# Optimization experiments

Hardware: AMD Instinct MI355X
Metric: run time of the kernel (lower is better)

Reference implementation:

```python
"""Hybrid bidirectional encoder block (Hymba-style parallel head groups).

One layer:  h = RMSNorm(x);  [q|k|v|u] = h @ W_in  (one combined input projection)
  head group A (half the mixing width, 8 heads x 64): 2-D neighbourhood attention over the
      token grid (row = t // 64, col = t % 64), window min(8, ROWS) x 16 clamped inside the grid,
      per-head QK RMS-norm, learned per-head relative-position bias over the 2-D offset.
  head group B (other half, 4 channel groups x 128): multi-scale centred mean pooling
      (windows 2/4/8/16, cumulative-sum form, border windows average valid positions only)
      minus the token, per-group linear map, learned per-channel scale.
  x = x + concat(A, B) @ W_out;   x = x + SwiGLU(RMSNorm(x)).
Inputs: x (BATCH, SEQ, D_MODEL) float32 plus per-layer parameters stacked on a leading DEPTH axis.
Output: (BATCH, SEQ, D_MODEL).
"""
import jax, jax.numpy as jnp
from jax import lax

D_MODEL = 1024
BATCH = 16
SEQ = 4096
DEPTH = 1

GRID_W = 64
NA_WIDTH = D_MODEL // 2
NA_HEADS = 8
NA_HEAD_DIM = NA_WIDTH // NA_HEADS
WIN_ROWS_MAX = 8
WIN_COLS = 16
POOL_WIDTH = D_MODEL - NA_WIDTH
POOL_WINDOWS = (2, 4, 8, 16)
POOL_GROUPS = len(POOL_WINDOWS)
POOL_GROUP_DIM = POOL_WIDTH // POOL_GROUPS
MIX_WIDTH = NA_WIDTH + POOL_WIDTH
IN_WIDTH = 3 * NA_WIDTH + POOL_WIDTH
D_FF = -(-8 * D_MODEL // (3 * 256)) * 256
EPS = 1e-6


def rms_norm(x, g):
    xf = x.astype(jnp.float32)
    y = xf * lax.rsqrt(jnp.mean(xf * xf, axis=-1, keepdims=True) + EPS)
    return (y * g.astype(jnp.float32)).astype(x.dtype)


def neighbourhood_attention(q, k, v, rpb):
    B, T, H, Dh = q.shape
    rows = T // GRID_W
    wr = min(WIN_ROWS_MAX, rows)
    q = q.reshape(B, rows, GRID_W, H, Dh)
    k = k.reshape(B, rows, GRID_W, H, Dh)
    v = v.reshape(B, rows, GRID_W, H, Dh)
    row_start = jnp.clip(jnp.arange(rows) - wr // 2, 0, rows - wr)
    cols = jnp.arange(GRID_W)
    col_idx = jnp.clip(cols - WIN_COLS // 2, 0, GRID_W - WIN_COLS)[:, None] + jnp.arange(WIN_COLS)
    col_rel = col_idx - cols[:, None] + (WIN_COLS - 1)
    rpb_cols = rpb.astype(jnp.float32)[:, :, col_rel]
    scale = Dh ** -0.5

    def one_row(r):
        rs = row_start[r]
        kb = lax.dynamic_slice_in_dim(k, rs, wr, axis=1)
        vb = lax.dynamic_slice_in_dim(v, rs, wr, axis=1)
        kg = kb[:, :, col_idx]
        vg = vb[:, :, col_idx]
        qr = lax.dynamic_index_in_dim(q, r, axis=1, keepdims=False)
        row_rel = rs + jnp.arange(wr) - r + (WIN_ROWS_MAX - 1)
        bias = jnp.transpose(rpb_cols[:, row_rel], (0, 2, 1, 3))
        s = jnp.einsum('bqhd,bwqkhd->bhqwk', qr, kg,
                       preferred_element_type=jnp.float32) * scale + bias[None]
        p = jax.nn.softmax(s.reshape(B, H, GRID_W, wr * WIN_COLS), axis=-1)
        p = p.reshape(B, H, GRID_W, wr, WIN_COLS).astype(v.dtype)
        return jnp.einsum('bhqwk,bwqkhd->bqhd', p, vg)

    out = lax.map(one_row, jnp.arange(rows))
    return jnp.moveaxis(out, 0, 1).reshape(B, T, H * Dh)


def multiscale_pool(u, w_pool, pool_scale):
    B, T, C = u.shape
    uf = u.astype(jnp.float32)
    csum = jnp.concatenate([jnp.zeros((B, 1, C), jnp.float32), jnp.cumsum(uf, axis=1)], axis=1)
    t = jnp.arange(T)
    outs = []
    for g, w in enumerate(POOL_WINDOWS):
        sl = slice(g * POOL_GROUP_DIM, (g + 1) * POOL_GROUP_DIM)
        lo = jnp.clip(t - w // 2, 0, T)
        hi = jnp.clip(t + w // 2, 0, T)
        cg = csum[:, :, sl]
        mean = (cg[:, hi] - cg[:, lo]) / (hi - lo).astype(jnp.float32)[:, None]
        outs.append(mean - uf[:, :, sl])
    d = jnp.stack(outs, axis=2).astype(u.dtype)
    y = jnp.einsum('btgc,gcd->btgd', d, w_pool).reshape(B, T, C)
    return y * pool_scale


def setup_inputs(seed: int = 0) -> dict:
    key = jax.random.key(seed)
    ks = jax.random.split(key, 14)
    f32 = jnp.float32
    nrm = lambda k, shape, fan_in: jax.random.normal(k, shape, f32) * fan_in ** -0.5
    gain = lambda k, shape: 1.0 + 0.02 * jax.random.normal(k, shape, f32)
    return {
        "x": jax.random.normal(ks[0], (BATCH, SEQ, D_MODEL), f32),
        "norm1_g": gain(ks[1], (DEPTH, D_MODEL)),
        "w_in": nrm(ks[2], (DEPTH, D_MODEL, IN_WIDTH), D_MODEL),
        "q_norm_g": gain(ks[3], (DEPTH, NA_HEAD_DIM)),
        "k_norm_g": gain(ks[4], (DEPTH, NA_HEAD_DIM)),
        "rpb": 0.1 * jax.random.normal(ks[5], (DEPTH, NA_HEADS, 2 * WIN_ROWS_MAX - 1, 2 * WIN_COLS - 1), f32),
        "w_pool": nrm(ks[6], (DEPTH, POOL_GROUPS, POOL_GROUP_DIM, POOL_GROUP_DIM), POOL_GROUP_DIM),
        "pool_scale": gain(ks[7], (DEPTH, POOL_WIDTH)),
        "w_out": nrm(ks[8], (DEPTH, MIX_WIDTH, D_MODEL), MIX_WIDTH),
        "norm2_g": gain(ks[9], (DEPTH, D_MODEL)),
        "w_gate": nrm(ks[10], (DEPTH, D_MODEL, D_FF), D_MODEL),
        "w_up": nrm(ks[11], (DEPTH, D_MODEL, D_FF), D_MODEL),
        "w_down": nrm(ks[12], (DEPTH, D_FF, D_MODEL), D_FF),
    }


def reference(x, norm1_g, w_in, q_norm_g, k_norm_g, rpb, w_pool, pool_scale, w_out,
              norm2_g, w_gate, w_up, w_down):
    B, T, _ = x.shape
    for l in range(DEPTH):
        h = rms_norm(x, norm1_g[l])
        proj = h @ w_in[l]
        q = proj[..., :NA_WIDTH].reshape(B, T, NA_HEADS, NA_HEAD_DIM)
        k = proj[..., NA_WIDTH:2 * NA_WIDTH].reshape(B, T, NA_HEADS, NA_HEAD_DIM)
        v = proj[..., 2 * NA_WIDTH:3 * NA_WIDTH].reshape(B, T, NA_HEADS, NA_HEAD_DIM)
        u = proj[..., 3 * NA_WIDTH:]
        q = rms_norm(q, q_norm_g[l])
        k = rms_norm(k, k_norm_g[l])
        a = neighbourhood_attention(q, k, v, rpb[l])
        p = multiscale_pool(u, w_pool[l], pool_scale[l])
        x = x + jnp.concatenate([a, p], axis=-1) @ w_out[l]
        h2 = rms_norm(x, norm2_g[l])
        x = x + (jax.nn.silu(h2 @ w_gate[l]) * (h2 @ w_up[l])) @ w_down[l]
    return x
```

## Files before the change

kernel.hip:

```cpp
#include <hip/hip_runtime.h>
#include <cstdio>
#include <cstdint>

#define LAS __attribute__((address_space(3)))
#define GAS __attribute__((address_space(1)))
typedef unsigned short bf16_t;
typedef short bf16x8 __attribute__((ext_vector_type(8)));
typedef short s16x4 __attribute__((ext_vector_type(4)));
typedef float f32x4 __attribute__((ext_vector_type(4)));
typedef float f32x2 __attribute__((ext_vector_type(2)));
typedef unsigned u32x4 __attribute__((ext_vector_type(4)));
typedef unsigned u32x2 __attribute__((ext_vector_type(2)));

constexpr int BATCH = 16, SEQ = 4096, D = 1024, M = BATCH * SEQ;
constexpr int NA = 512, NHEAD = 8, HD = 64, NIN = 2048, FF = 2816, NGU = 2 * FF;
constexpr float EPS = 1e-6f;
constexpr float LOG2E = 1.4426950408889634f;

__device__ __forceinline__ unsigned cvt_pk_bf16(float lo, float hi) { unsigned r; asm volatile("v_cvt_pk_bf16_f32 %0, %1, %2" : "=v"(r) : "v"(lo), "v"(hi)); return r; }

namespace pg8 {
constexpr int BM = 256, BK = 64, HALF = 128, HTB = HALF * BK * 2, STAGE_BYTES = 8 * HTB, NXCD = 8, WGM = 8;

__host__ __device__ __forceinline__ int lds_byte(int r, int c) { const int st = (r >> 4) * 2 + (c >> 5), rr = r & 15, cc = c & 31, ob = rr * 64 + cc * 2; return st * 1024 + (ob ^ (((ob >> 9) & 1) << 5)); }
__host__ __device__ __forceinline__ void stage_rc(int b, int& R, int& C) { const int st = b / 1024, sb = b % 1024, swz = sb ^ (((sb >> 9) & 1) << 5); R = (st >> 1) * 16 + swz / 64; C = (st & 1) * 32 + (swz % 64) / 2; }
__host__ __device__ __forceinline__ int perm32(int rho) { const int n = rho >> 4, i = rho & 15; return 8 * (i >> 2) + 4 * n + (i & 3); }

struct Unit { int pm, pn; };
struct Gemm { const bf16_t* A; const bf16_t* Bt; int M, N, K; };

struct StaticOrder {
    int nM, nN, nwg, G, c;
    __host__ __device__ void init(int M_, int N_, int G_, int c_) { nM = M_ / BM; nN = N_ / BM; nwg = nM * nN; G = G_; c = c_; }
    __host__ __device__ bool next(int i, Unit& u) const {
        const long L = (long)i * G + c; if (L >= nwg) return false;
        int wgid = (int)L; { const int q = nwg / NXCD, r = nwg % NXCD, xcd = wgid % NXCD, off = wgid / NXCD; wgid = (xcd < r ? xcd * (q + 1) : r * (q + 1) + (xcd - r) * q) + off; }
        const int nig = WGM * nN, gid = wgid / nig, fm = gid * WGM, gsz = (nM - fm) < WGM ? (nM - fm) : WGM;
        u.pm = fm + ((wgid % nig) % gsz); u.pn = (wgid % nig) / gsz; return true;
    }
    __device__ __forceinline__ void a_ready(const Unit&) const {}
    __device__ __forceinline__ void done(const Unit&) const {}
};


struct EpiIn {
    static constexpr bool PERM = true, AFTER_DRAIN = false;
    bf16_t* QKVZ; const LAS float* gl;
    __device__ __forceinline__ void operator()(const f32x4 (&acc)[2][2][4][2], const Unit& u, int wr, int wc, int fr, int fq) const {
        const int kind = u.pn >> 1;
        bf16_t* base = QKVZ + (size_t)kind * ((size_t)M * NA) + (u.pn & 1) * 256 + wc * 64 + 8 * fq;
        const int row0 = u.pm * BM + wr * 64 + fr;
        if (kind < 2) {
            const LAS float* g = gl + 64 * kind + 8 * fq;
            f32x4 gv[2][2];
#pragma unroll
            for (int bj = 0; bj < 2; ++bj)
#pragma unroll
                for (int n = 0; n < 2; ++n) gv[bj][n] = *(const LAS f32x4*)(g + 32 * bj + 4 * n);
            float ss[8];
#pragma unroll
            for (int i = 0; i < 8; ++i) { const int ai = i >> 2, m = i & 3; float a = 0.f;
#pragma unroll
                for (int bj = 0; bj < 2; ++bj)
#pragma unroll
                    for (int n = 0; n < 2; ++n) { const f32x4 v = acc[ai][bj][m][n]; a += (v[0] * v[0] + v[1] * v[1]) + (v[2] * v[2] + v[3] * v[3]); }
                ss[i] = a; }
#pragma unroll
            for (int i = 0; i < 8; ++i) ss[i] += __shfl_xor(ss[i], 16);
#pragma unroll
            for (int i = 0; i < 8; ++i) ss[i] += __shfl_xor(ss[i], 32);
#pragma unroll
            for (int i = 0; i < 8; ++i) { const int ai = i >> 2, m = i & 3;
                bf16_t* rowp = base + (size_t)(row0 + ai * HALF + m * 16) * NA;
                const float r = __builtin_amdgcn_rsqf(ss[i] * (1.0f / 64.0f) + EPS);
#pragma unroll
                for (int bj = 0; bj < 2; ++bj) {
                    const f32x4 v0 = acc[ai][bj][m][0] * r * gv[bj][0], v1 = acc[ai][bj][m][1] * r * gv[bj][1];
                    u32x4 w; w.x = cvt_pk_bf16(v0[0], v0[1]); w.y = cvt_pk_bf16(v0[2], v0[3]); w.z = cvt_pk_bf16(v1[0], v1[1]); w.w = cvt_pk_bf16(v1[2], v1[3]);
                    *(u32x4*)(rowp + bj * 32) = w; }
            }
        } else {
#pragma unroll
            for (int ai = 0; ai < 2; ++ai)
#pragma unroll
                for (int m = 0; m < 4; ++m) {
                    bf16_t* rowp = base + (size_t)(row0 + ai * HALF + m * 16) * NA;
#pragma unroll
                    for (int bj = 0; bj < 2; ++bj) {
                        const f32x4 v0 = acc[ai][bj][m][0], v1 = acc[ai][bj][m][1];
                        u32x4 w; w.x = cvt_pk_bf16(v0[0], v0[1]); w.y = cvt_pk_bf16(v0[2], v0[3]); w.z = cvt_pk_bf16(v1[0], v1[1]); w.w = cvt_pk_bf16(v1[2], v1[3]);
                        *(u32x4*)(rowp + bj * 32) = w; }
                }
        }
    }
};

struct EpiOut {
    static constexpr bool PERM = true, AFTER_DRAIN = false;
    const float* x; bf16_t* XB; float* ss;
    __device__ __forceinline__ void operator()(const f32x4 (&acc)[2][2][4][2], const Unit& u, int wr, int wc, int fr, int fq) const {
        const int row0 = u.pm * BM + wr * 64 + fr, col0 = u.pn * BM + wc * 32 + 8 * fq;
        const size_t off0 = (size_t)row0 * D + col0;
        const float* __restrict__ xp = x + off0; bf16_t* __restrict__ bp = XB + off0;
        f32x4 xa[8][4]; float part[8];
#define EO_LOAD(i) do { const size_t o_ = (size_t)(((i) >> 2) * HALF + ((i) & 3) * 16) * D; \
        xa[i][0] = *(const f32x4*)(xp + o_); xa[i][1] = *(const f32x4*)(xp + o_ + 4); xa[i][2] = *(const f32x4*)(xp + o_ + HALF); xa[i][3] = *(const f32x4*)(xp + o_ + HALF + 4); } while (0)
        EO_LOAD(0); EO_LOAD(1); EO_LOAD(2); EO_LOAD(3);
        asm volatile("" ::: "memory");
#pragma unroll
        for (int i = 0; i < 8; ++i) { const int ai = i >> 2, m = i & 3; const size_t o_ = (size_t)(ai * HALF + m * 16) * D; float p = 0.f;
#pragma unroll
            for (int bj = 0; bj < 2; ++bj) {
                const f32x4 v0 = acc[ai][bj][m][0] + xa[i][2 * bj], v1 = acc[ai][bj][m][1] + xa[i][2 * bj + 1];
                u32x4 w; w.x = cvt_pk_bf16(v0[0], v0[1]); w.y = cvt_pk_bf16(v0[2], v0[3]); w.z = cvt_pk_bf16(v1[0], v1[1]); w.w = cvt_pk_bf16(v1[2], v1[3]);
                *(u32x4*)(bp + o_ + bj * HALF) = w;
                p += (v0[0] * v0[0] + v0[1] * v0[1]) + (v0[2] * v0[2] + v0[3] * v0[3]) + (v1[0] * v1[0] + v1[1] * v1[1]) + (v1[2] * v1[2] + v1[3] * v1[3]); }
            part[i] = p;
            if (i + 4 < 8) { EO_LOAD((i + 4) & 7); }
            asm volatile("" ::: "memory"); }
#undef EO_LOAD
#pragma unroll
        for (int i = 0; i < 8; ++i) part[i] += __shfl_xor(part[i], 16);
#pragma unroll
        for (int i = 0; i < 8; ++i) part[i] += __shfl_xor(part[i], 32);
        if (fq == 0) {
#pragma unroll
            for (int i = 0; i < 8; ++i) atomicAdd(ss + row0 + (i >> 2) * HALF + (i & 3) * 16, part[i]);
        }
    }
};

struct EpiGU {
    static constexpr bool PERM = true, AFTER_DRAIN = false;
    bf16_t* ACT; const float* ss;
    __device__ __forceinline__ void operator()(const f32x4 (&acc)[2][2][4][2], const Unit& u, int wr, int wc, int fr, int fq) const {
        const int row0 = u.pm * BM + wr * 64 + fr, col0 = u.pn * HALF + wc * 32 + 8 * fq;
        float sv[8];
#pragma unroll
        for (int i = 0; i < 8; ++i) sv[i] = ss[row0 + (i >> 2) * HALF + (i & 3) * 16];
// ... 136 lines not shown
        for (int a = 0; a < 2; ++a)
#pragma unroll
            for (int b = 0; b < 2; ++b)
#pragma unroll
                for (int m = 0; m < 4; ++m)
#pragma unroll
                    for (int n = 0; n < 2; ++n) acc[a][b][m][n] = (f32x4){0.f, 0.f, 0.f, 0.f};
        cur = nxt; cA = nA; cB = nB; ++ui;
        if constexpr (ALIGN_EPI) { if (wr == 1) PG8_BAR; }
    }
    PG8_WAIT_V(0);
    if constexpr (!ALIGN_EPI) { if (wr == 0) PG8_BAR; }
    PG8_BAR;
#undef PG8_SA
#undef PG8_SB
#undef PG8_STAGE
#undef PG8_LDA
#undef PG8_LDB
#undef PG8_MMA
#undef PG8_WAIT_V
#undef PG8_WAIT_L
#undef PG8_BAR
#undef PG8_SCHED
}
}

constexpr int NWAVES = 8;
#ifndef MK_N_LAUNCHES
#define MK_N_LAUNCHES 1
#endif
constexpr int N_LAUNCHES = MK_N_LAUNCHES;
constexpr int PER_PHASE = 6;
#ifndef PG8_SP2
#define PG8_SP2 true
#endif

constexpr size_t MiB = 1u << 20;
constexpr size_t WS_CTL = 0, CTL_ZERO_BYTES = 1 * MiB;
constexpr size_t WS_WIN = 2 * MiB;
constexpr size_t WS_WOUT = 6 * MiB;
constexpr size_t WS_WGU = 8 * MiB;
constexpr size_t WS_WDN = 20 * MiB;
constexpr size_t WS_XN = 32 * MiB;
constexpr size_t WS_QKVZ = 160 * MiB;
constexpr size_t WS_ACT = 416 * MiB;
constexpr size_t WS_XB = 768 * MiB;
constexpr size_t WS_END = 896 * MiB;
static_assert(WS_WGU + (size_t)NGU * D * 2 <= WS_WDN && WS_WDN + (size_t)D * FF * 2 <= WS_XN && WS_ACT + (size_t)M * FF * 2 <= WS_END, "d_ws map");
constexpr int CW_BAR = 4096;
constexpr int CW_SS = 65536;
static_assert((size_t)(CW_SS + M) * 4 <= CTL_ZERO_BYTES, "ss inside the memset region");

constexpr int RING_OFF = 0, RING_BYTES = 131072;
constexpr int LDSCTL_OFF = RING_BYTES, MISC_OFF = LDSCTL_OFF + 320;
constexpr int LDS_GAIN_OFF = LDSCTL_OFF + 512;
constexpr int LDS_BYTES = 147456;

typedef GAS unsigned gu32;
#define RLX_AGENT __ATOMIC_RELAXED, __HIP_MEMORY_SCOPE_AGENT
#define LDS_WAIT() asm volatile("s_waitcnt lgkmcnt(0)" ::: "memory")
__device__ __forceinline__ unsigned f2bf(float f) { unsigned u = __builtin_bit_cast(unsigned, f); return (u + 0x7fffu + ((u >> 16) & 1u)) >> 16; }
__device__ __forceinline__ unsigned pk2(float lo, float hi) { return f2bf(lo) | (f2bf(hi) << 16); }
__device__ __forceinline__ float bflo(unsigned w) { return __builtin_bit_cast(float, w << 16); }
__device__ __forceinline__ float bfhi(unsigned w) { return __builtin_bit_cast(float, w & 0xffff0000u); }

#define XB_TMO      128
#define XB_XCNT(j)  (256  + 64 * (j))
#define XB_XSUB(j)  (1280 + 64 * (j))
#define XB_XGEN(j)  (2304 + 64 * (j))
#define XB_TOP      3328
#define XB_TOPGEN   3392
#define XCD_BAR_WORDS 3456
#define XB_SPIN_CAP (1u << 18)

__device__ __forceinline__ unsigned xb_ld(unsigned* p)              { return __hip_atomic_load(p, __ATOMIC_RELAXED, __HIP_MEMORY_SCOPE_AGENT); }
__device__ __forceinline__ unsigned xb_add(unsigned* p, unsigned v) { return __hip_atomic_fetch_add(p, v, __ATOMIC_RELAXED, __HIP_MEMORY_SCOPE_AGENT); }
__device__ __forceinline__ unsigned xb_xcc_id() { return (unsigned)__builtin_amdgcn_s_getreg((3 << 11) | 20) & 0xFu; }
#define XB_SPIN(cond, bar) do { unsigned _sp = 0; while (cond) { __builtin_amdgcn_s_sleep(1); \
    if ((++_sp & 255u) == 0u) { if (xb_ld(&(bar)[XB_TMO])) break; if (_sp > XB_SPIN_CAP) { atomicAdd(&(bar)[XB_TMO], 1u); break; } } } } while (0)

struct XcdBarrier { unsigned* bar; unsigned x; volatile LAS unsigned* st; };

__device__ __forceinline__ XcdBarrier xcd_barrier_post(unsigned* bar, volatile LAS unsigned* st) {
    XcdBarrier b; b.bar = bar; b.x = xb_xcc_id(); b.st = st;
    if (threadIdx.x == 0) (void)xb_add(&bar[XB_XCNT(b.x)], 1u);
    return b;
}
__device__ __forceinline__ void xcd_barrier_complete(unsigned* bar, unsigned x, unsigned& nloc, unsigned& nx) {
    const unsigned G = gridDim.x * gridDim.y * gridDim.z;
    unsigned sum, cnt, mine, sp = 0u;
    for (;;) {
        sum = 0u; cnt = 0u; mine = 0u;
#pragma unroll
        for (unsigned j = 0; j < 16; ++j) { const unsigned c = xb_ld(&bar[XB_XCNT(j)]); sum += c; cnt += (c > 0u) ? 1u : 0u; mine = (j == x) ? c : mine; }
        if (sum == G) break;
        __builtin_amdgcn_s_sleep(1);
        if ((++sp & 255u) == 0u) { if (xb_ld(&bar[XB_TMO])) break; if (sp > XB_SPIN_CAP) { atomicAdd(&bar[XB_TMO], 1u); break; } }
    }
    nloc = mine > 0u ? mine : 1u; nx = cnt > 0u ? cnt : 1u;
}
__device__ __forceinline__ void xcd_barrier(const XcdBarrier& b) {
    asm volatile("s_waitcnt vmcnt(0)" ::: "memory");
    __syncthreads();
    if (threadIdx.x == 0) {
        unsigned* bar = b.bar;
        __builtin_amdgcn_s_waitcnt(0);
        unsigned nloc = b.st[0], nx = b.st[1];
        if (nloc == 0u) { xcd_barrier_complete(bar, b.x, nloc, nx); b.st[0] = nloc; b.st[1] = nx; }
        const unsigned old = xb_add(&bar[XB_XSUB(b.x)], 1u);
// ... 73 lines not shown
template <int R> __device__ __forceinline__ void rms_rows(const float* x, const f32x4 (&gg)[4], bf16_t* XN, int m0, int lane) {
    f32x4 v[R][4]; float s[R];
#pragma unroll
    for (int r = 0; r < R; ++r) { const GAS f32x4* xr = (const GAS f32x4*)(x + (size_t)(m0 + r) * D) + lane;
#pragma unroll
        for (int j = 0; j < 4; ++j) v[r][j] = xr[64 * j]; }
#pragma unroll
    for (int r = 0; r < R; ++r) { float a = 0.f;
#pragma unroll
        for (int j = 0; j < 4; ++j) a += (v[r][j].x * v[r][j].x + v[r][j].y * v[r][j].y) + (v[r][j].z * v[r][j].z + v[r][j].w * v[r][j].w);
        s[r] = a; }
#pragma unroll
    for (int o = 1; o < 64; o <<= 1) {
#pragma unroll
        for (int r = 0; r < R; ++r) s[r] += __shfl_xor(s[r], o); }
#pragma unroll
    for (int r = 0; r < R; ++r) { const float rstd = __builtin_amdgcn_rsqf(s[r] * (1.f / D) + EPS);
        GAS unsigned long long* o8 = (GAS unsigned long long*)(XN + (size_t)(m0 + r) * D) + lane;
#pragma unroll
        for (int j = 0; j < 4; ++j) o8[64 * j] = (unsigned long long)pk2(v[r][j].x * rstd * gg[j].x, v[r][j].y * rstd * gg[j].y) | ((unsigned long long)pk2(v[r][j].z * rstd * gg[j].z, v[r][j].w * rstd * gg[j].w) << 32); }
}

__device__ __forceinline__ void p0_prologue(Frame& F) {
    LAS float* scr = (LAS float*)(F.lds + RING_OFF + F.wave * 16384);
    if (F.wave >= 4) {
        const int gw = F.vcu * 4 + (F.wave - 4), NGW = F.G * 4;
        constexpr int KB = D / 64;
        constexpr int I_QKV = KB * (3 * NA / 32), I_O = KB * (D / 32), I_G = KB * (FF / 32), I_DN = (FF / 64) * (D / 32);
        constexpr int NITEMS = I_QKV + I_O + 2 * I_G + I_DN;
        for (int it = gw; it < (D / 8) * (NA / 32); it += NGW) { const int nb = it & 15, kb = it >> 4; p0_fold_item(F.w_in, F.w_pool, F.pscale, 8 * kb, 32 * nb, F.Win_t, win_drow(3 * NA + 32 * nb), F.lane); }
        for (int it = gw; it < NITEMS; it += NGW) {
            int r = it;
            if (r < I_QKV) { const int nb = r % (3 * NA / 32), kb = r / (3 * NA / 32); p0_transpose_item(F.w_in, NIN, D, 64 * kb, 32 * nb, nullptr, F.Win_t, win_drow(32 * nb), scr, F.lane); continue; } r -= I_QKV;
            if (r < I_O) { const int nb = r % (D / 32), kb = r / (D / 32); p0_transpose_item(F.w_out, D, D, 64 * kb, 32 * nb, nullptr, F.Wout_t, 32 * nb, scr, F.lane); continue; } r -= I_O;
            if (r < 2 * I_G) { const int up = r >= I_G; if (up) r -= I_G; const int nb = r % (FF / 32), kb = r / (FF / 32), n0 = 32 * nb;
                p0_transpose_item(up ? F.w_up : F.w_gate, FF, D, 64 * kb, n0, F.g2, F.Wgu_t, 256 * (n0 >> 7) + (n0 & 127) + 128 * up, scr, F.lane); continue; } r -= 2 * I_G;
            { const int nb = r % (D / 32), kb = r / (D / 32); p0_transpose_item(F.w_down, D, FF, 64 * kb, 32 * nb, nullptr, F.Wdn_t, 32 * nb, scr, F.lane); }
        }
    }
    f32x4 gg[4];
#pragma unroll
    for (int j = 0; j < 4; ++j) gg[j] = *((const f32x4*)F.g1 + F.lane + 64 * j);
    const int RPW = (M + F.G - 1) / F.G, rbeg = F.vcu * RPW, rend = (rbeg + RPW) < M ? (rbeg + RPW) : M, nb8 = (rend - rbeg) / 8;
    volatile LAS unsigned* tick = F.MISC + 16;
    for (;;) {
        unsigned t = 0; if (F.lane == 0) t = __hip_atomic_fetch_add((LAS unsigned*)tick, 1u, __ATOMIC_RELAXED, __HIP_MEMORY_SCOPE_WORKGROUP);
        t = __builtin_amdgcn_readfirstlane(t);
        if ((int)t >= nb8) break;
        rms_rows<8>(F.x, gg, F.XN, rbeg + 8 * (int)t, F.lane);
    }
    if (F.wave == 0) for (int m = rbeg + 8 * nb8; m < rend; ++m) rms_rows<1>(F.x, gg, F.XN, m, F.lane);
}

constexpr int AT_A = 0;
constexpr int AT_B = 61440;
constexpr int AT_TAB = 122880;
static_assert(AT_TAB + 15 * 64 * 4 <= RING_BYTES, "attention LDS map");
__device__ __forceinline__ int rs_of(int r) { int v = r - 4; v = v < 0 ? 0 : v; return v > 56 ? 56 : v; }

struct AttnUnit { int b, h, j, r0, krow_lo, nrows, kc0; };
__device__ __forceinline__ AttnUnit attn_decode(int un) {
    AttnUnit u; const int bh = un >> 5, rc = (un >> 2) & 7; u.j = un & 3; u.b = bh >> 3; u.h = bh & 7;
    u.r0 = 8 * rc; u.krow_lo = rs_of(u.r0); u.nrows = rs_of(u.r0 + 7) + 8 - u.krow_lo;
    u.kc0 = (u.j == 0) ? 0 : (u.j == 1) ? 8 : (u.j == 2) ? 24 : 32;
    return u;
}
__device__ __forceinline__ void glds16(const void* gsrc, unsigned lds_dst) { unsigned keep;
    asm volatile("s_mov_b32 %0, m0\n\ts_mov_b32 m0, %2\n\ts_nop 0\n\tglobal_load_lds_dwordx4 %1, off\n\ts_mov_b32 m0, %0" : "=&s"(keep) : "v"(gsrc), "s"(lds_dst) : "memory"); }
#define ATT_WAIT_BAR() do { asm volatile("s_waitcnt vmcnt(0) lgkmcnt(0)" ::: "memory"); __builtin_amdgcn_s_barrier(); asm volatile("" ::: "memory"); } while (0)
template <int KIND> __device__ __forceinline__ void attn_dma(unsigned dst, const bf16_t* src, const AttnUnit& u, int wid, int lane) {
    const int np = u.nrows * 4;
    const char* base = (const char*)(src + ((size_t)(u.b * SEQ + u.krow_lo * 64 + u.kc0)) * NA + u.h * HD);
#pragma unroll
    for (int it = 0; it < 8; ++it) {
        const int pi = it * 8 + wid;
        if (pi < np) {
            const int ts = 8 * pi + (lane >> 3), pos = ts & 31, w = ts >> 5;
            int kk, sw;
            if (KIND == 0) { kk = ((pos >> 4) & 1) * 4 + ((pos >> 2) & 3) * 8 + (pos & 3); sw = (ts >> 1) & 7; }
            else { kk = (pos & 0x13) | ((pos & 4) << 1) | ((pos & 8) >> 1); sw = ((ts >> 1) & 3) << 1; }
            const int ch = (lane & 7) ^ sw;
            const char* gp = base + (size_t)(w * 64 + kk) * (NA * 2) + ch * 16;
            glds16(gp, (unsigned)__builtin_amdgcn_readfirstlane(dst + pi * 1024));
        }
    }
}

__device__ __forceinline__ void p2_attention(Frame& F, const bf16_t* Qg, const bf16_t* Kg, const bf16_t* Vg, bf16_t* MIX) {
    const int lane = F.lane, wid = F.wave;
    LAS unsigned char* lds = F.lds;
    const unsigned lds0 = (unsigned)(size_t)F.lds;
    const int q = lane & 15, g = lane >> 4;
    constexpr int NUNITS = BATCH * NHEAD * 32;
    for (int uidx = F.vcu * 16; uidx < NUNITS; uidx += F.G * 16) {
        const int h = (uidx >> 5) & 7;
        __syncthreads();
        {   LAS float* tab = (LAS float*)(lds + AT_TAB);
            for (int i = F.tid; i < 15 * 64; i += NWAVES * 64) { const int rr = i >> 6, cc = (i & 63) - 16; tab[i] = (cc >= 0 && cc < 31) ? F.rpb[h * 465 + rr * 31 + cc] * LOG2E : 0.f; } }
        AttnUnit u = attn_decode(uidx);
        attn_dma<0>(lds0 + AT_A, Kg, u, wid, lane);
        bf16x8 qf0, qf1;
        { const bf16_t* qp = Qg + ((size_t)(u.b * SEQ + (u.r0 + wid) * 64 + 16 * u.j + q)) * NA + u.h * HD + 8 * g; qf0 = *(const bf16x8*)qp; qf1 = *(const bf16x8*)(qp + 32); }
        ATT_WAIT_BAR();
        for (int ui = 0; ui < 16; ++ui) {
            asm volatile("" : "+v"(qf0), "+v"(qf1));
            attn_dma<1>(lds0 + AT_B, Vg, u, wid, lane);
            const int r = u.r0 + wid, rs = rs_of(r), wbase = rs - u.krow_lo;
            const int cq = 16 * u.j + q;
            int cs = cq - 8; cs = cs < 0 ? 0 : cs; cs = cs > 48 ? 48 : cs;
            f32x4 sc[8][2];
            {
                const int x0 = g ^ (q >> 1);
                const LAS unsigned char* ka = lds + AT_A + wbase * 4096 + q * 128;
                const LAS unsigned char* k0p = ka + x0 * 16;
                const LAS unsigned char* k1p = ka + (x0 ^ 4) * 16;
#pragma unroll
                for (int wl = 0; wl < 8; ++wl)
#pragma unroll
                    for (int blk = 0; blk < 2; ++blk) {
                        const bf16x8 k0 = *(const LAS bf16x8*)(k0p + wl * 4096 + blk * 2048), k1 = *(const LAS bf16x8*)(k1p + wl * 4096 + blk * 2048);
                        f32x4 a = (f32x4){0.f, 0.f, 0.f, 0.f};
                        a = __builtin_amdgcn_mfma_f32_16x16x32_bf16(k0, qf0, a, 0, 0, 0);
                        a = __builtin_amdgcn_mfma_f32_16x16x32_bf16(k1, qf1, a, 0, 0, 0);
                        sc[wl][blk] = a;
                    }
            }
            const LAS float* tab = (const LAS float*)(lds + AT_TAB) + (rs - r + 7) * 64 + 16 + (u.kc0 - cq + 15) + 8 * g;
            const int voff = u.kc0 + 8 * g - cs;
            float mx = -INFINITY;
#pragma unroll
            for (int wl = 0; wl < 8; ++wl)
#pragma unroll
                for (int blk = 0; blk < 2; ++blk)
#pragma unroll
                    for (int e = 0; e < 4; ++e) {
                        const int ep = 4 * blk + e;
                        float s = sc[wl][blk][e] + tab[wl * 64 + ep];
                        s = ((unsigned)(voff + ep) < 16u) ? s : -INFINITY;
                        sc[wl][blk][e] = s; mx = fmaxf(mx, s);
                    }
            mx = fmaxf(mx, __shfl_xor(mx, 16)); mx = fmaxf(mx, __shfl_xor(mx, 32));
            float l = 0.f; u32x4 pw[8];
#pragma unroll
            for (int wl = 0; wl < 8; ++wl) {
                float p[8];
#pragma unroll
                for (int blk = 0; blk < 2; ++blk)
#pragma unroll
                    for (int e = 0; e < 4; ++e) { p[4 * blk + e] = __builtin_amdgcn_exp2f(sc[wl][blk][e] - mx); l += p[4 * blk + e]; }
                pw[wl].x = cvt_pk_bf16(p[0], p[1]); pw[wl].y = cvt_pk_bf16(p[2], p[3]); pw[wl].z = cvt_pk_bf16(p[4], p[5]); pw[wl].w = cvt_pk_bf16(p[6], p[7]);
            }
            l += __shfl_xor(l, 16); l += __shfl_xor(l, 32);
            const float il = __builtin_amdgcn_rcpf(l);
            ATT_WAIT_BAR();
            AttnUnit un = u; bf16x8 nq0 = qf0, nq1 = qf1;
            if (ui < 15) {
                un = attn_decode(uidx + ui + 1);
                attn_dma<0>(lds0 + AT_A, Kg, un, wid, lane);
                const bf16_t* qp = Qg + ((size_t)(un.b * SEQ + (un.r0 + wid) * 64 + 16 * un.j + q)) * NA + un.h * HD + 8 * g; nq0 = *(const bf16x8*)qp; nq1 = *(const bf16x8*)(qp + 32);
            }
            f32x4 o[4];
#pragma unroll
            for (int n = 0; n < 4; ++n) o[n] = (f32x4){0.f, 0.f, 0.f, 0.f};
            {
                const int qr = q >> 2, p = lane & 3;
                const int pos_lo = (g >> 1) * 16 + (g & 1) * 4 + qr, sw = ((g & 1) * 2 + (qr >> 1)) << 1;
                const LAS unsigned char* vb = lds + AT_B + (wbase * 32 + pos_lo) * 128 + (p >> 1) * 16 + (p & 1) * 8;
                const LAS unsigned char* vn[4];
#pragma unroll
                for (int n = 0; n < 4; ++n) vn[n] = vb + ((2 * n) ^ sw) * 16;
#pragma unroll
                for (int wl = 0; wl < 8; ++wl) {
                    const bf16x8 pf = __builtin_bit_cast(bf16x8, pw[wl]);
#pragma unroll
                    for (int n = 0; n < 4; ++n) {
                        const s16x4 lo = __builtin_bit_cast(s16x4, __builtin_amdgcn_ds_read_tr16_b64_v4i16((LAS s16x4*)(vn[n] + wl * 4096)));
                        const s16x4 hi = __builtin_bit_cast(s16x4, __builtin_amdgcn_ds_read_tr16_b64_v4i16((LAS s16x4*)(vn[n] + wl * 4096 + 1024)));
                        const bf16x8 vf = (bf16x8){lo[0], lo[1], lo[2], lo[3], hi[0], hi[1], hi[2], hi[3]};
                        o[n] = __builtin_amdgcn_mfma_f32_16x16x32_bf16(vf, pf, o[n], 0, 0, 0);
                    }
                }
            }
            bf16_t* op = MIX + ((size_t)(u.b * SEQ + r * 64 + cq)) * D + u.h * HD + 4 * g;
#pragma unroll
            for (int n = 0; n < 4; ++n) { u32x2 w; w.x = cvt_pk_bf16(o[n][0] * il, o[n][1] * il); w.y = cvt_pk_bf16(o[n][2] * il, o[n][3] * il); *(u32x2*)(op + 16 * n) = w; }
            ATT_WAIT_BAR();
            u = un; qf0 = nq0; qf1 = nq1;
        }
    }
}

__device__ __forceinline__ void up8(const u32x4 w, float (&v)[8]) {
    v[0] = bflo(w.x); v[1] = bfhi(w.x); v[2] = bflo(w.y); v[3] = bfhi(w.y); v[4] = bflo(w.z); v[5] = bfhi(w.z); v[6] = bflo(w.w); v[7] = bfhi(w.w);
}
__device__ __forceinline__ void pool_run(const bf16_t* __restrict__ Zg, bf16_t* __restrict__ MIX, int gw, int lane) {
    const int tb = 32 * gw, b = tb >> 12, t0 = tb & (SEQ - 1);
    const int half = 1 << (lane >> 4);
    const bf16_t* zb = Zg + (size_t)(b * SEQ) * NA + 8 * lane;
    bf16_t* ob = MIX + (size_t)(b * SEQ) * D + NA + 8 * lane;
    float S[8];
#pragma unroll
    for (int e = 0; e < 8; ++e) S[e] = 0.f;
    {   u32x4 w[16];
#pragma unroll
        for (int d = 0; d < 16; ++d) { int i = t0 + d - 8; i = i < 0 ? 0 : i; i = i > SEQ - 1 ? SEQ - 1 : i; w[d] = *(const u32x4*)(zb + (size_t)i * NA); }
#pragma unroll
        for (int d = 0; d < 16; ++d) { const int dd = d - 8, i = t0 + dd; const float mk = (dd >= -half && dd < half && i >= 0 && i < SEQ) ? 1.f : 0.f; float v[8]; up8(w[d], v);
#pragma unroll
            for (int e = 0; e < 8; ++e) S[e] += mk * v[e]; } }
    for (int c = 0; c < 4; ++c) {
        u32x4 zt[8], za[8], zs[8];
#pragma unroll
        for (int k = 0; k < 8; ++k) { const int t = t0 + 8 * c + k; int ia = t + half, is = t - half; ia = ia > SEQ - 1 ? SEQ - 1 : ia; is = is < 0 ? 0 : is;
            zt[k] = *(const u32x4*)(zb + (size_t)t * NA); za[k] = *(const u32x4*)(zb + (size_t)ia * NA); zs[k] = *(const u32x4*)(zb + (size_t)is * NA); }
#pragma unroll
        for (int k = 0; k < 8; ++k) { const int t = t0 + 8 * c + k;
            const int lo = (t - half) < 0 ? 0 : (t - half), hi = (t + half) > SEQ ? SEQ : (t + half);
            const float inv = 1.0f / (float)(hi - lo);
            float v[8]; up8(zt[k], v);
            u32x4 w;
            w.x = cvt_pk_bf16(S[0] * inv - v[0], S[1] * inv - v[1]); w.y = cvt_pk_bf16(S[2] * inv - v[2], S[3] * inv - v[3]);
            w.z = cvt_pk_bf16(S[4] * inv - v[4], S[5] * inv - v[5]); w.w = cvt_pk_bf16(S[6] * inv - v[6], S[7] * inv - v[7]);
            *(u32x4*)(ob + (size_t)t * D) = w;
            const float ma = (t + half < SEQ) ? 1.f : 0.f, ms = (t - half >= 0) ? 1.f : 0.f;
            float a[8], s[8]; up8(za[k], a); up8(zs[k], s);
#pragma unroll
            for (int e = 0; e < 8; ++e) S[e] += ma * a[e] - ms * s[e]; }
    }
}

__device__ __forceinline__ void p2_mixer(Frame& F) {
    const bf16_t* Qg = F.QKVZ; const bf16_t* Kg = F.QKVZ + (size_t)M * NA; const bf16_t* Vg = F.QKVZ + 2 * (size_t)M * NA; const bf16_t* Zg = F.QKVZ + 3 * (size_t)M * NA;
    bf16_t* MIX = F.XN;
    for (int gw = F.vcu * NWAVES + F.wave; gw < M / 32; gw += F.G * NWAVES) pool_run(Zg, MIX, gw, F.lane);
    p2_attention(F, Qg, Kg, Vg, MIX);
    __syncthreads();
}

struct Args { const float* in[13]; float* out; unsigned char* ws; int ph_lo, ph_hi, li, pad; };
__global__ void __launch_bounds__(NWAVES * 64, 2) fwd_megakernel(Args args) {
// ... 85 lines not shown
```

Measured before the change: 1.597 ms.

## Store Q/K/V head-major and widen attention units to 32 query columns

The input-projection epilogue now writes Q, K and V in a head-major (batch, head, seq, 64) layout instead of token-major with a 512-element row stride. The attention K/V DMA reads contiguous 128-byte rows from it. Each attention unit now covers 32 query columns (two 16-column blocks) over a 40-column K/V slab, instead of 16 columns over 32. This halves the unit count and cuts redundant K/V loads from overlapping windows. The cost is a larger LDS footprint (LDS size raised to 160 KiB, control block moved) and more live registers per wave, which may reduce occupancy.

```diff
diff --git a/kernel.hip b/kernel.hip
--- a/kernel.hip
+++ b/kernel.hip
@@ -48,8 +48,10 @@
     bf16_t* QKVZ; const LAS float* gl;
     __device__ __forceinline__ void operator()(const f32x4 (&acc)[2][2][4][2], const Unit& u, int wr, int wc, int fr, int fq) const {
         const int kind = u.pn >> 1;
-        bf16_t* base = QKVZ + (size_t)kind * ((size_t)M * NA) + (u.pn & 1) * 256 + wc * 64 + 8 * fq;
         const int row0 = u.pm * BM + wr * 64 + fr;
+        const int head = 4 * (u.pn & 1) + wc; const size_t rstride = kind < 3 ? HD : NA;
+        bf16_t* base = QKVZ + (size_t)kind * ((size_t)M * NA) + 8 * fq
+                     + (kind < 3 ? ((size_t)((row0 >> 12) * NHEAD + head) * SEQ + (row0 & (SEQ - 1))) * HD : (size_t)row0 * NA + head * HD);
         if (kind < 2) {
             const LAS float* g = gl + 64 * kind + 8 * fq;
             f32x4 gv[2][2];
@@ -71,7 +73,7 @@
             for (int i = 0; i < 8; ++i) ss[i] += __shfl_xor(ss[i], 32);
 #pragma unroll
             for (int i = 0; i < 8; ++i) { const int ai = i >> 2, m = i & 3;
-                bf16_t* rowp = base + (size_t)(row0 + ai * HALF + m * 16) * NA;
+                bf16_t* rowp = base + (size_t)(ai * HALF + m * 16) * rstride;
                 const float r = __builtin_amdgcn_rsqf(ss[i] * (1.0f / 64.0f) + EPS);
 #pragma unroll
                 for (int bj = 0; bj < 2; ++bj) {
@@ -84,7 +86,7 @@
             for (int ai = 0; ai < 2; ++ai)
 #pragma unroll
                 for (int m = 0; m < 4; ++m) {
-                    bf16_t* rowp = base + (size_t)(row0 + ai * HALF + m * 16) * NA;
+                    bf16_t* rowp = base + (size_t)(ai * HALF + m * 16) * rstride;
 #pragma unroll
                     for (int bj = 0; bj < 2; ++bj) {
                         const f32x4 v0 = acc[ai][bj][m][0], v1 = acc[ai][bj][m][1];
@@ -327,9 +329,9 @@
 static_assert((size_t)(CW_SS + M) * 4 <= CTL_ZERO_BYTES, "ss inside the memset region");
 
 constexpr int RING_OFF = 0, RING_BYTES = 131072;
-constexpr int LDSCTL_OFF = RING_BYTES, MISC_OFF = LDSCTL_OFF + 320;
+constexpr int LDSCTL_OFF = 157696, MISC_OFF = LDSCTL_OFF + 320;
 constexpr int LDS_GAIN_OFF = LDSCTL_OFF + 512;
-constexpr int LDS_BYTES = 147456;
+constexpr int LDS_BYTES = 163840;
 
 typedef GAS unsigned gu32;
 #define RLX_AGENT __ATOMIC_RELAXED, __HIP_MEMORY_SCOPE_AGENT
@@ -509,35 +511,33 @@
     if (F.wave == 0) for (int m = rbeg + 8 * nb8; m < rend; ++m) rms_rows<1>(F.x, gg, F.XN, m, F.lane);
 }
 
+constexpr int AT_IMG = 15 * 40 * 128;
 constexpr int AT_A = 0;
-constexpr int AT_B = 61440;
-constexpr int AT_TAB = 122880;
-static_assert(AT_TAB + 15 * 64 * 4 <= RING_BYTES, "attention LDS map");
+constexpr int AT_B = AT_IMG;
+constexpr int AT_TAB = 2 * AT_IMG;
+static_assert(AT_TAB + 15 * 64 * 4 <= LDSCTL_OFF, "attention LDS map");
 __device__ __forceinline__ int rs_of(int r) { int v = r - 4; v = v < 0 ? 0 : v; return v > 56 ? 56 : v; }
 
-struct AttnUnit { int b, h, j, r0, krow_lo, nrows, kc0; };
+struct AttnUnit { int b, h, jh, r0, krow_lo, nrows; };
 __device__ __forceinline__ AttnUnit attn_decode(int un) {
-    AttnUnit u; const int bh = un >> 5, rc = (un >> 2) & 7; u.j = un & 3; u.b = bh >> 3; u.h = bh & 7;
+    AttnUnit u; const int bh = un >> 4, rc = (un >> 1) & 7; u.jh = un & 1; u.b = bh >> 3; u.h = bh & 7;
     u.r0 = 8 * rc; u.krow_lo = rs_of(u.r0); u.nrows = rs_of(u.r0 + 7) + 8 - u.krow_lo;
-    u.kc0 = (u.j == 0) ? 0 : (u.j == 1) ? 8 : (u.j == 2) ? 24 : 32;
     return u;
 }
 __device__ __forceinline__ void glds16(const void* gsrc, unsigned lds_dst) { unsigned keep;
     asm volatile("s_mov_b32 %0, m0\n\ts_mov_b32 m0, %2\n\ts_nop 0\n\tglobal_load_lds_dwordx4 %1, off\n\ts_mov_b32 m0, %0" : "=&s"(keep) : "v"(gsrc), "s"(lds_dst) : "memory"); }
 #define ATT_WAIT_BAR() do { asm volatile("s_waitcnt vmcnt(0) lgkmcnt(0)" ::: "memory"); __builtin_amdgcn_s_barrier(); asm volatile("" ::: "memory"); } while (0)
 template <int KIND> __device__ __forceinline__ void attn_dma(unsigned dst, const bf16_t* src, const AttnUnit& u, int wid, int lane) {
-    const int np = u.nrows * 4;
-    const char* base = (const char*)(src + ((size_t)(u.b * SEQ + u.krow_lo * 64 + u.kc0)) * NA + u.h * HD);
-#pragma unroll
-    for (int it = 0; it < 8; ++it) {
+    const int np = u.nrows * 5;
+    const char* base = (const char*)(src + ((size_t)(u.b * NHEAD + u.h) * SEQ + u.krow_lo * 64 + 24 * u.jh) * HD);
+#pragma unroll
+    for (int it = 0; it < 10; ++it) {
         const int pi = it * 8 + wid;
         if (pi < np) {
-            const int ts = 8 * pi + (lane >> 3), pos = ts & 31, w = ts >> 5;
-            int kk, sw;
-            if (KIND == 0) { kk = ((pos >> 4) & 1) * 4 + ((pos >> 2) & 3) * 8 + (pos & 3); sw = (ts >> 1) & 7; }
-            else { kk = (pos & 0x13) | ((pos & 4) << 1) | ((pos & 8) >> 1); sw = ((ts >> 1) & 3) << 1; }
+            const int w = (pi * 205) >> 10, p = pi - 5 * w, c = 8 * p + (lane >> 3);
+            const int sw = (KIND == 0) ? (((c >> 1) & 1) | (((c >> 3) & 3) << 1)) : ((((c >> 1) & 1) << 1) | (((c >> 3) & 1) << 2));
             const int ch = (lane & 7) ^ sw;
-            const char* gp = base + (size_t)(w * 64 + kk) * (NA * 2) + ch * 16;
+            const char* gp = base + (w * 64 + c) * (HD * 2) + ch * 16;
             glds16(gp, (unsigned)__builtin_amdgcn_readfirstlane(dst + pi * 1024));
         }
     }
@@ -548,101 +548,115 @@
     LAS unsigned char* lds = F.lds;
     const unsigned lds0 = (unsigned)(size_t)F.lds;
     const int q = lane & 15, g = lane >> 4;
-    constexpr int NUNITS = BATCH * NHEAD * 32;
-    for (int uidx = F.vcu * 16; uidx < NUNITS; uidx += F.G * 16) {
-        const int h = (uidx >> 5) & 7;
+    constexpr int NUNITS = BATCH * NHEAD * 16, UW = 8;
+    for (int uidx = F.vcu * UW; uidx < NUNITS; uidx += F.G * UW) {
+        const int h = (uidx >> 4) & 7;
         __syncthreads();
         {   LAS float* tab = (LAS float*)(lds + AT_TAB);
             for (int i = F.tid; i < 15 * 64; i += NWAVES * 64) { const int rr = i >> 6, cc = (i & 63) - 16; tab[i] = (cc >= 0 && cc < 31) ? F.rpb[h * 465 + rr * 31 + cc] * LOG2E : 0.f; } }
         AttnUnit u = attn_decode(uidx);
         attn_dma<0>(lds0 + AT_A, Kg, u, wid, lane);
-        bf16x8 qf0, qf1;
-        { const bf16_t* qp = Qg + ((size_t)(u.b * SEQ + (u.r0 + wid) * 64 + 16 * u.j + q)) * NA + u.h * HD + 8 * g; qf0 = *(const bf16x8*)qp; qf1 = *(const bf16x8*)(qp + 32); }
+        bf16x8 qf[2][2];
+#pragma unroll
+        for (int jb = 0; jb < 2; ++jb) { const bf16_t* qp = Qg + ((size_t)(u.b * NHEAD + u.h) * SEQ + (u.r0 + wid) * 64 + 32 * u.jh + 16 * jb + q) * HD + 8 * g; qf[jb][0] = *(const bf16x8*)qp; qf[jb][1] = *(const bf16x8*)(qp + 32); }
         ATT_WAIT_BAR();
-        for (int ui = 0; ui < 16; ++ui) {
-            asm volatile("" : "+v"(qf0), "+v"(qf1));
+        for (int ui = 0; ui < UW; ++ui) {
+            asm volatile("" : "+v"(qf[0][0]), "+v"(qf[0][1]), "+v"(qf[1][0]), "+v"(qf[1][1]));
             attn_dma<1>(lds0 + AT_B, Vg, u, wid, lane);
             const int r = u.r0 + wid, rs = rs_of(r), wbase = rs - u.krow_lo;
-            const int cq = 16 * u.j + q;
-            int cs = cq - 8; cs = cs < 0 ? 0 : cs; cs = cs > 48 ? 48 : cs;
-            f32x4 sc[8][2];
-            {
-                const int x0 = g ^ (q >> 1);
-                const LAS unsigned char* ka = lds + AT_A + wbase * 4096 + q * 128;
-                const LAS unsigned char* k0p = ka + x0 * 16;
-                const LAS unsigned char* k1p = ka + (x0 ^ 4) * 16;
+            u32x4 pw[2][8]; float il[2];
+#pragma unroll
+            for (int jb = 0; jb < 2; ++jb) {
+                const int o = 8 * jb, kcol0 = 24 * u.jh + o, cq = 32 * u.jh + 16 * jb + q;
+                int cs = cq - 8; cs = cs < 0 ? 0 : cs; cs = cs > 48 ? 48 : cs;
+                f32x4 sc[8][2];
+                {
+                    const int fk = ((q >> 1) & 1) | (((jb + (q >> 2)) & 3) << 1), x0 = g ^ fk;
+                    const LAS unsigned char* ka = lds + AT_A + (wbase * 40 + o + 8 * (q >> 2) + (q & 3)) * 128;
+                    const LAS unsigned char* k0p = ka + x0 * 16;
+                    const LAS unsigned char* k1p = ka + (x0 ^ 4) * 16;
+#pragma unroll
+                    for (int wl = 0; wl < 8; ++wl)
+#pragma unroll
+                        for (int blk = 0; blk < 2; ++blk) {
+                            const bf16x8 k0 = *(const LAS bf16x8*)(k0p + wl * 5120 + blk * 512), k1 = *(const LAS bf16x8*)(k1p + wl * 5120 + blk * 512);
+                            f32x4 a = (f32x4){0.f, 0.f, 0.f, 0.f};
+                            a = __builtin_amdgcn_mfma_f32_16x16x32_bf16(k0, qf[jb][0], a, 0, 0, 0);
+                            a = __builtin_amdgcn_mfma_f32_16x16x32_bf16(k1, qf[jb][1], a, 0, 0, 0);
+                            sc[wl][blk] = a;
+                        }
+                }
+                const LAS float* tab = (const LAS float*)(lds + AT_TAB) + (rs - r + 7) * 64 + 16 + (kcol0 - cq + 15) + 8 * g;
+                const int voff = kcol0 + 8 * g - cs;
+                float mx = -INFINITY;
 #pragma unroll
                 for (int wl = 0; wl < 8; ++wl)
 #pragma unroll
-                    for (int blk = 0; blk < 2; ++blk) {
-                        const bf16x8 k0 = *(const LAS bf16x8*)(k0p + wl * 4096 + blk * 2048), k1 = *(const LAS bf16x8*)(k1p + wl * 4096 + blk * 2048);
-                        f32x4 a = (f32x4){0.f, 0.f, 0.f, 0.f};
-                        a = __builtin_amdgcn_mfma_f32_16x16x32_bf16(k0, qf0, a, 0, 0, 0);
-                        a = __builtin_amdgcn_mfma_f32_16x16x32_bf16(k1, qf1, a, 0, 0, 0);
-                        sc[wl][blk] = a;
-                    }
+                    for (int blk = 0; blk < 2; ++blk)
+#pragma unroll
+                        for (int e = 0; e < 4; ++e) {
+                            const int ep = 4 * blk + e;
+                            float s_ = sc[wl][blk][e] + tab[wl * 64 + ep];
+                            s_ = ((unsigned)(voff + ep) < 16u) ? s_ : -INFINITY;
+                            sc[wl][blk][e] = s_; mx = fmaxf(mx, s_);
+                        }
+                mx = fmaxf(mx, __shfl_xor(mx, 16)); mx = fmaxf(mx, __shfl_xor(mx, 32));
+                float l = 0.f;
+#pragma unroll
+                for (int wl = 0; wl < 8; ++wl) {
+                    float p[8];
+#pragma unroll
+                    for (int blk = 0; blk < 2; ++blk)
+#pragma unroll
+                        for (int e = 0; e < 4; ++e) { p[4 * blk + e] = __builtin_amdgcn_exp2f(sc[wl][blk][e] - mx); l += p[4 * blk + e]; }
+                    pw[jb][wl].x = cvt_pk_bf16(p[0], p[1]); pw[jb][wl].y = cvt_pk_bf16(p[2], p[3]); pw[jb][wl].z = cvt_pk_bf16(p[4], p[5]); pw[jb][wl].w = cvt_pk_bf16(p[6], p[7]);
+                }
+                l += __shfl_xor(l, 16); l += __shfl_xor(l, 32);
+                il[jb] = __builtin_amdgcn_rcpf(l);
             }
-            const LAS float* tab = (const LAS float*)(lds + AT_TAB) + (rs - r + 7) * 64 + 16 + (u.kc0 - cq + 15) + 8 * g;
-            const int voff = u.kc0 + 8 * g - cs;
-            float mx = -INFINITY;
-#pragma unroll
-            for (int wl = 0; wl < 8; ++wl)
-#pragma unroll
-                for (int blk = 0; blk < 2; ++blk)
-#pragma unroll
-                    for (int e = 0; e < 4; ++e) {
-                        const int ep = 4 * blk + e;
-                        float s = sc[wl][blk][e] + tab[wl * 64 + ep];
-                        s = ((unsigned)(voff + ep) < 16u) ? s : -INFINITY;
-                        sc[wl][blk][e] = s; mx = fmaxf(mx, s);
-                    }
-            mx = fmaxf(mx, __shfl_xor(mx, 16)); mx = fmaxf(mx, __shfl_xor(mx, 32));
-            float l = 0.f; u32x4 pw[8];
-#pragma unroll
-            for (int wl = 0; wl < 8; ++wl) {
-                float p[8];
-#pragma unroll
-                for (int blk = 0; blk < 2; ++blk)
-#pragma unroll
-                    for (int e = 0; e < 4; ++e) { p[4 * blk + e] = __builtin_amdgcn_exp2f(sc[wl][blk][e] - mx); l += p[4 * blk + e]; }
-                pw[wl].x = cvt_pk_bf16(p[0], p[1]); pw[wl].y = cvt_pk_bf16(p[2], p[3]); pw[wl].z = cvt_pk_bf16(p[4], p[5]); pw[wl].w = cvt_pk_bf16(p[6], p[7]);
-            }
-            l += __shfl_xor(l, 16); l += __shfl_xor(l, 32);
-            const float il = __builtin_amdgcn_rcpf(l);
             ATT_WAIT_BAR();
-            AttnUnit un = u; bf16x8 nq0 = qf0, nq1 = qf1;
-            if (ui < 15) {
+            AttnUnit un = u; bf16x8 nq[2][2];
+#pragma unroll
+            for (int jb = 0; jb < 2; ++jb) { nq[jb][0] = qf[jb][0]; nq[jb][1] = qf[jb][1]; }
+            if (ui < UW - 1) {
                 un = attn_decode(uidx + ui + 1);
                 attn_dma<0>(lds0 + AT_A, Kg, un, wid, lane);
-                const bf16_t* qp = Qg + ((size_t)(un.b * SEQ + (un.r0 + wid) * 64 + 16 * un.j + q)) * NA + un.h * HD + 8 * g; nq0 = *(const bf16x8*)qp; nq1 = *(const bf16x8*)(qp + 32);
+#pragma unroll
+                for (int jb = 0; jb < 2; ++jb) { const bf16_t* qp = Qg + ((size_t)(un.b * NHEAD + un.h) * SEQ + (un.r0 + wid) * 64 + 32 * un.jh + 16 * jb + q) * HD + 8 * g; nq[jb][0] = *(const bf16x8*)qp; nq[jb][1] = *(const bf16x8*)(qp + 32); }
             }
-            f32x4 o[4];
-#pragma unroll
-            for (int n = 0; n < 4; ++n) o[n] = (f32x4){0.f, 0.f, 0.f, 0.f};
-            {
-                const int qr = q >> 2, p = lane & 3;
-                const int pos_lo = (g >> 1) * 16 + (g & 1) * 4 + qr, sw = ((g & 1) * 2 + (qr >> 1)) << 1;
-                const LAS unsigned char* vb = lds + AT_B + (wbase * 32 + pos_lo) * 128 + (p >> 1) * 16 + (p & 1) * 8;
-                const LAS unsigned char* vn[4];
-#pragma unroll
-                for (int n = 0; n < 4; ++n) vn[n] = vb + ((2 * n) ^ sw) * 16;
-#pragma unroll
-                for (int wl = 0; wl < 8; ++wl) {
-                    const bf16x8 pf = __builtin_bit_cast(bf16x8, pw[wl]);
-#pragma unroll
-                    for (int n = 0; n < 4; ++n) {
-                        const s16x4 lo = __builtin_bit_cast(s16x4, __builtin_amdgcn_ds_read_tr16_b64_v4i16((LAS s16x4*)(vn[n] + wl * 4096)));
-                        const s16x4 hi = __builtin_bit_cast(s16x4, __builtin_amdgcn_ds_read_tr16_b64_v4i16((LAS s16x4*)(vn[n] + wl * 4096 + 1024)));
-                        const bf16x8 vf = (bf16x8){lo[0], lo[1], lo[2], lo[3], hi[0], hi[1], hi[2], hi[3]};
-                        o[n] = __builtin_amdgcn_mfma_f32_16x16x32_bf16(vf, pf, o[n], 0, 0, 0);
+#pragma unroll
+            for (int jb = 0; jb < 2; ++jb) {
+                const int o = 8 * jb, cq = 32 * u.jh + 16 * jb + q;
+                f32x4 ov[4];
+#pragma unroll
+                for (int n = 0; n < 4; ++n) ov[n] = (f32x4){0.f, 0.f, 0.f, 0.f};
+                {
+                    const int qr = q >> 2, p = lane & 3;
+                    const int fv = (((qr >> 1) & 1) << 1) | (((jb + g) & 1) << 2);
+                    const LAS unsigned char* vb = lds + AT_B + (wbase * 40 + o + 8 * g + qr) * 128 + (p >> 1) * 16 + (p & 1) * 8;
+                    const LAS unsigned char* vn[4];
+#pragma unroll
+                    for (int n = 0; n < 4; ++n) vn[n] = vb + ((2 * n) ^ fv) * 16;
+#pragma unroll
+                    for (int wl = 0; wl < 8; ++wl) {
+                        const bf16x8 pf = __builtin_bit_cast(bf16x8, pw[jb][wl]);
+#pragma unroll
+                        for (int n = 0; n < 4; ++n) {
+                            const s16x4 lo = __builtin_bit_cast(s16x4, __builtin_amdgcn_ds_read_tr16_b64_v4i16((LAS s16x4*)(vn[n] + wl * 5120)));
+                            const s16x4 hi = __builtin_bit_cast(s16x4, __builtin_amdgcn_ds_read_tr16_b64_v4i16((LAS s16x4*)(vn[n] + wl * 5120 + 512)));
+                            const bf16x8 vf = (bf16x8){lo[0], lo[1], lo[2], lo[3], hi[0], hi[1], hi[2], hi[3]};
+                            ov[n] = __builtin_amdgcn_mfma_f32_16x16x32_bf16(vf, pf, ov[n], 0, 0, 0);
+                        }
                     }
                 }
+                bf16_t* op = MIX + ((size_t)(u.b * SEQ + r * 64 + cq)) * D + u.h * HD + 4 * g;
+#pragma unroll
+                for (int n = 0; n < 4; ++n) { u32x2 w; w.x = cvt_pk_bf16(ov[n][0] * il[jb], ov[n][1] * il[jb]); w.y = cvt_pk_bf16(ov[n][2] * il[jb], ov[n][3] * il[jb]); *(u32x2*)(op + 16 * n) = w; }
             }
-            bf16_t* op = MIX + ((size_t)(u.b * SEQ + r * 64 + cq)) * D + u.h * HD + 4 * g;
-#pragma unroll
-            for (int n = 0; n < 4; ++n) { u32x2 w; w.x = cvt_pk_bf16(o[n][0] * il, o[n][1] * il); w.y = cvt_pk_bf16(o[n][2] * il, o[n][3] * il); *(u32x2*)(op + 16 * n) = w; }
             ATT_WAIT_BAR();
-            u = un; qf0 = nq0; qf1 = nq1;
+            u = un;
+#pragma unroll
+            for (int jb = 0; jb < 2; ++jb) { qf[jb][0] = nq[jb][0]; qf[jb][1] = nq[jb][1]; }
         }
     }
 }
```

Result: no change. 1.567 ms (-1.9%).
